# Kernel tuning notes

Measured on AMD Instinct MI355X. Metric: run time of the kernel, lower is better.

The kernel has to match this reference:

```python
"""Hybrid decoder trunk: DEPTH layers, each with four parallel causal token mixers plus a squared-ReLU MLP.

Each layer: h = RMSNorm(x); one combined projection of h gives q/k/v for four mixers
(stick-breaking attention, dilated sliding-window attention, forgetting attention,
differential attention), FoX forget logits and per-branch gate logits. Every branch output
(256 wide) is projected to D_MODEL, the branches are merged by per-channel sigmoid gates, and
one output projection is added to the residual. Then x += W_down relu(W_up RMSNorm(x))^2.
A final RMSNorm is applied. Input x: (BATCH, SEQ, D_MODEL) float32. Output: same shape.
"""
import math
import jax, jax.numpy as jnp
from jax import lax
import numpy as np

D_MODEL = 1024
BATCH = 8
SEQ = 2048
DEPTH = 2

HEAD_DIM = 64
BLOCK_Q = 128
N_SB_HEADS = 4
DIL_PATTERNS = ((128, 1), (512, 4), (2048, 16))
N_DIL_GROUPS = len(DIL_PATTERNS)
N_DIL_HEADS = 4
N_FOX_HEADS = 4
N_DIFF_HEADS = 4
DIFF_QK_DIM = HEAD_DIM // 2
N_BRANCH = 4
BRANCH_WIDTH = 4 * HEAD_DIM
D_FF = 4 * D_MODEL
RMS_EPS = 1e-6
N_ALIBI = N_DIL_GROUPS * N_DIL_HEADS + N_DIFF_HEADS

SB_W = N_SB_HEADS * HEAD_DIM
DIL_W = N_DIL_GROUPS * N_DIL_HEADS * HEAD_DIM
FOX_W = N_FOX_HEADS * HEAD_DIM
DIFF_QK_W = N_DIFF_HEADS * 2 * DIFF_QK_DIM
DIFF_V_W = N_DIFF_HEADS * HEAD_DIM
GATE_W = N_BRANCH * D_MODEL
SPLIT_SIZES = (SB_W,) * 3 + (DIL_W,) * 3 + (FOX_W,) * 3 + (N_FOX_HEADS,) + (DIFF_QK_W, DIFF_QK_W, DIFF_V_W) + (GATE_W,)
D_IN = sum(SPLIT_SIZES)
SPLIT_OFFSETS = tuple(sum(SPLIT_SIZES[:i + 1]) for i in range(len(SPLIT_SIZES) - 1))


def rms_norm(x, g):
    xf = x.astype(jnp.float32)
    y = xf * lax.rsqrt(jnp.mean(xf * xf, axis=-1, keepdims=True) + RMS_EPS)
    return (y * g.astype(jnp.float32)).astype(x.dtype)


def alibi_slopes():
    return jnp.asarray(2.0 ** (-8.0 * np.arange(1, N_ALIBI + 1) / N_ALIBI), dtype=jnp.float32)


def _stick_breaking(q_blk, k, v, dist):
    z = jnp.einsum('bqhd,bshd->bhqs', q_blk, k).astype(jnp.float32) * (HEAD_DIM ** -0.5)
    strict = dist > 0
    log_keep = jnp.where(strict, jax.nn.log_sigmoid(-z), 0.0)
    log_between = lax.cumsum(log_keep, axis=3, reverse=True) - log_keep
    a = jnp.where(strict, jnp.exp(jax.nn.log_sigmoid(z) + log_between), 0.0)
    return jnp.einsum('bhqs,bshd->bqhd', a.astype(v.dtype), v)


def _dilated(q_blk, k, v, t_idx, slopes):
    outs, lses = [], []
    for g, (window, dil) in enumerate(DIL_PATTERNS):
        dists = dil * jnp.arange(window // dil + 1)
        idx = t_idx[:, None] - dists[None, :]
        valid = idx >= 0
        idx = jnp.maximum(idx, 0)
        kg = jnp.take(k[:, :, g], idx, axis=1)
        vg = jnp.take(v[:, :, g], idx, axis=1)
        s = jnp.einsum('bqhd,bqnhd->bhqn', q_blk[:, :, g], kg).astype(jnp.float32) * (HEAD_DIM ** -0.5)
        s = s - slopes[g][:, None, None] * dists.astype(jnp.float32)
        s = jnp.where(valid, s, -jnp.inf)
        lse = jax.nn.logsumexp(s, axis=-1)
        p = jnp.exp(s - lse[..., None])
        outs.append(jnp.einsum('bhqn,bqnhd->bqhd', p.astype(v.dtype), vg))
        lses.append(lse)
    alpha = jax.nn.softmax(jnp.stack(lses, axis=0), axis=0)
    alpha = jnp.transpose(alpha, (0, 1, 3, 2))[..., None]
    return jnp.sum(alpha.astype(v.dtype) * jnp.stack(outs, axis=0), axis=0)


def _forgetting(q_blk, k, v, cum_blk, cum, dist):
    s = jnp.einsum('bqhd,bshd->bhqs', q_blk, k).astype(jnp.float32) * (HEAD_DIM ** -0.5)
    s = s + jnp.transpose(cum_blk, (0, 2, 1))[..., None] - jnp.transpose(cum, (0, 2, 1))[:, :, None, :]
    p = jax.nn.softmax(jnp.where(dist >= 0, s, -jnp.inf), axis=-1)
    return jnp.einsum('bhqs,bshd->bqhd', p.astype(v.dtype), v)


def _differential(q_blk, k, v, dist, slopes, lam):
    s = jnp.einsum('bqhcd,bshcd->bchqs', q_blk, k).astype(jnp.float32) * (DIFF_QK_DIM ** -0.5)
    s = s - slopes[:, None, None] * dist.astype(jnp.float32)
    p = jax.nn.softmax(jnp.where(dist >= 0, s, -jnp.inf), axis=-1)
    w = p[:, 0] - lam * p[:, 1]
    return jnp.einsum('bhqs,bshd->bqhd', w.astype(v.dtype), v)


def _token_mixers(h, w_in, b_forget, lam, diff_g, diff_out_scale, slopes_dil, slopes_diff):
    bsz, seq, _ = h.shape
    proj = h @ w_in
    (qa, ka, va, qb, kb, vb, qc, kc, vc, f_logit, qd, kd, vd, gate_logit) = jnp.split(proj, SPLIT_OFFSETS, axis=-1)
    qa, ka, va = (a.reshape(bsz, seq, N_SB_HEADS, HEAD_DIM) for a in (qa, ka, va))
    qb, kb, vb = (a.reshape(bsz, seq, N_DIL_GROUPS, N_DIL_HEADS, HEAD_DIM) for a in (qb, kb, vb))
    qc, kc, vc = (a.reshape(bsz, seq, N_FOX_HEADS, HEAD_DIM) for a in (qc, kc, vc))
    qd, kd = (a.reshape(bsz, seq, N_DIFF_HEADS, 2, DIFF_QK_DIM) for a in (qd, kd))
    vd = vd.reshape(bsz, seq, N_DIFF_HEADS, HEAD_DIM)
    log_f = jax.nn.log_sigmoid(f_logit.astype(jnp.float32) + b_forget.astype(jnp.float32))
    cum = jnp.cumsum(log_f, axis=1)
    s_idx = jnp.arange(seq)

    def block(q0):
        t_idx = q0 + jnp.arange(BLOCK_Q)
        dist = t_idx[:, None] - s_idx[None, :]
        sl = lambda a: lax.dynamic_slice_in_dim(a, q0, BLOCK_Q, axis=1)
        return (_stick_breaking(sl(qa), ka, va, dist),
                _dilated(sl(qb), kb, vb, t_idx, slopes_dil),
                _forgetting(sl(qc), kc, vc, sl(cum), cum, dist),
                _differential(sl(qd), kd, vd, dist, slopes_diff, lam))

    o_a, o_b, o_c, o_d = lax.map(block, jnp.arange(seq // BLOCK_Q) * BLOCK_Q)
    unblock = lambda o: jnp.moveaxis(o, 0, 1).reshape(bsz, seq, o.shape[3], o.shape[4])
    o_d = rms_norm(unblock(o_d), diff_g) * diff_out_scale
    ys = jnp.stack([unblock(o_a), unblock(o_b), unblock(o_c), o_d], axis=2)
    return ys.reshape(bsz, seq, N_BRANCH, BRANCH_WIDTH), gate_logit


def setup_inputs(seed: int = 0) -> dict:
    key = jax.random.key(seed)
    ks = jax.random.split(key, 16)
    nrm = lambda k, shape, scale: jax.random.normal(k, shape, jnp.float32) * scale
    return {
        'x': nrm(ks[0], (BATCH, SEQ, D_MODEL), 1.0),
        'mix_norm_g': 1.0 + nrm(ks[1], (DEPTH, D_MODEL), 0.05),
        'w_in': nrm(ks[2], (DEPTH, D_MODEL, D_IN), D_MODEL ** -0.5),
        'b_forget': jax.random.uniform(ks[3], (DEPTH, N_FOX_HEADS), jnp.float32, 1.0, 4.0),
        'lambda_q1': nrm(ks[4], (DEPTH, DIFF_QK_DIM), 0.1),
        'lambda_k1': nrm(ks[5], (DEPTH, DIFF_QK_DIM), 0.1),
        'lambda_q2': nrm(ks[6], (DEPTH, DIFF_QK_DIM), 0.1),
        'lambda_k2': nrm(ks[7], (DEPTH, DIFF_QK_DIM), 0.1),
        'diff_norm_g': 1.0 + nrm(ks[8], (DEPTH, HEAD_DIM), 0.05),
        'w_branch': nrm(ks[9], (DEPTH, N_BRANCH, BRANCH_WIDTH, D_MODEL), BRANCH_WIDTH ** -0.5),
        'w_out': nrm(ks[10], (DEPTH, D_MODEL, D_MODEL), D_MODEL ** -0.5),
        'mlp_norm_g': 1.0 + nrm(ks[11], (DEPTH, D_MODEL), 0.05),
        'w_up': nrm(ks[12], (DEPTH, D_MODEL, D_FF), D_MODEL ** -0.5),
        'w_down': nrm(ks[13], (DEPTH, D_FF, D_MODEL), D_FF ** -0.5),
        'final_norm_g': 1.0 + nrm(ks[14], (D_MODEL,), 0.05),
    }


def reference(x, mix_norm_g, w_in, b_forget, lambda_q1, lambda_k1, lambda_q2, lambda_k2, diff_norm_g, w_branch, w_out, mlp_norm_g, w_up, w_down, final_norm_g):
    bsz, seq, _ = x.shape
    slopes = alibi_slopes()
    n0, n1 = N_DIL_HEADS, N_DIL_HEADS + N_DIFF_HEADS
    slopes_dil = jnp.stack([slopes[:n0], slopes[n1:n1 + N_DIL_HEADS], slopes[n1 + N_DIL_HEADS:]], axis=0)
    slopes_diff = slopes[n0:n1]
    for l in range(DEPTH):
        lambda_init = 0.8 - 0.6 * math.exp(-0.3 * l)
        lam = (jnp.exp(jnp.sum(lambda_q1[l].astype(jnp.float32) * lambda_k1[l].astype(jnp.float32)))
               - jnp.exp(jnp.sum(lambda_q2[l].astype(jnp.float32) * lambda_k2[l].astype(jnp.float32))) + lambda_init)
        h = rms_norm(x, mix_norm_g[l])
        ys, gate_logit = _token_mixers(h, w_in[l], b_forget[l], lam, diff_norm_g[l], 1.0 - lambda_init, slopes_dil, slopes_diff)
        branch = jnp.einsum('bsnc,ncd->bsnd', ys, w_branch[l])
        gates = jax.nn.sigmoid(gate_logit.reshape(bsz, seq, N_BRANCH, D_MODEL))
        x = x + jnp.sum(gates * branch, axis=2) @ w_out[l]
        h = rms_norm(x, mlp_norm_g[l])
        x = x + jnp.square(jax.nn.relu(h @ w_up[l])) @ w_down[l]
    return rms_norm(x, final_norm_g)
```

## Files before the change

### kernel.hip

```cpp
#include <hip/hip_runtime.h>
#include <hip/hip_cooperative_groups.h>
#include <cstdio>
#include <cstdint>
namespace cg = cooperative_groups;

#define LAS __attribute__((address_space(3)))
typedef unsigned short bf16_t;
typedef short bf16x8 __attribute__((ext_vector_type(8)));
typedef float f32x4 __attribute__((ext_vector_type(4)));
typedef float f32x16 __attribute__((ext_vector_type(16)));
typedef unsigned u32x4 __attribute__((ext_vector_type(4)));
typedef unsigned u32x2 __attribute__((ext_vector_type(2)));
typedef float f32x2_t __attribute__((ext_vector_type(2)));
typedef __bf16 bf16x2_t __attribute__((ext_vector_type(2)));

constexpr int DM = 1024, BATCH = 8, SEQ = 2048, DEPTH = 2, TOK = BATCH * SEQ, DFF = 4096, DIN = 8708;
constexpr int HT = TOK / 2;
constexpr int NPROJ = 35 * 256;
constexpr int LDQK = 6 * 256;
constexpr int HSEQ = SEQ * 64;
constexpr float LOG2E = 1.4426950408889634f, LN2 = 0.6931471805599453f;
constexpr float RMS_EPS = 1e-6f;

constexpr size_t MiB = 1u << 20;
constexpr size_t WS_CTL = 0, CTL_BYTES = 65536;
constexpr int CW_BAR = 4096;
constexpr size_t WS_SSQ = 1 * MiB;
constexpr size_t WS_WIN = 2 * MiB;
constexpr size_t WS_WUP = WS_WIN, WS_WDN = WS_WIN + 8 * MiB;
constexpr size_t WS_WB = 20 * MiB;
constexpr size_t WS_WOUT = 24 * MiB;
constexpr size_t WS_XB = 26 * MiB;
constexpr size_t WS_MERGED = 58 * MiB;
constexpr size_t WS_YS = 90 * MiB;
constexpr size_t WS_DILO = 106 * MiB;
constexpr size_t WS_LSE = 118 * MiB;
constexpr size_t WS_LSE2 = 118 * MiB + 512 * 1024;
constexpr size_t WS_FL = 119 * MiB + 512 * 1024;
constexpr size_t WS_QK = 120 * MiB;
constexpr size_t WS_KF = 144 * MiB;
constexpr size_t WS_VT = 168 * MiB;
constexpr size_t WS_GATE = 192 * MiB;
constexpr size_t WS_HMLP = 120 * MiB;
constexpr size_t WS_END = 256 * MiB;

constexpr int LDS_BYTES = 147456;
constexpr int NWAVES = 8;

__device__ __forceinline__ unsigned cvtpk(float lo, float hi) { f32x2_t v = {lo, hi}; bf16x2_t b = __builtin_convertvector(v, bf16x2_t); return __builtin_bit_cast(unsigned, b); }
__device__ __forceinline__ float bflo(unsigned w) { return __uint_as_float(w << 16); }
__device__ __forceinline__ float bfhi(unsigned w) { return __uint_as_float(w & 0xffff0000u); }
__device__ __forceinline__ float ex2(float x) { return __builtin_amdgcn_exp2f(x); }
__device__ __forceinline__ float lg2(float x) { return __builtin_amdgcn_logf(x); }
__device__ __forceinline__ float x32_sum(float v) { auto r = __builtin_amdgcn_permlane32_swap(__float_as_uint(v), __float_as_uint(v), false, false); return __uint_as_float(r[0]) + __uint_as_float(r[1]); }
__device__ __forceinline__ float x32_max(float v) { auto r = __builtin_amdgcn_permlane32_swap(__float_as_uint(v), __float_as_uint(v), false, false); return fmaxf(__uint_as_float(r[0]), __uint_as_float(r[1])); }
__device__ __forceinline__ float x32_partner(float v, int hi) { auto r = __builtin_amdgcn_permlane32_swap(__float_as_uint(v), __float_as_uint(v), false, false); return hi ? __uint_as_float(r[0]) : __uint_as_float(r[1]); }
template <int X> __device__ __forceinline__ float swz_xor(float v) { return __uint_as_float((unsigned)__builtin_amdgcn_ds_swizzle((int)__float_as_uint(v), (X << 10) | 0x1f)); }
__device__ __forceinline__ float x16_sum(float v) { return v + swz_xor<16>(v); }
__device__ __forceinline__ float wave_sum(float v) { v += swz_xor<1>(v); v += swz_xor<2>(v); v += swz_xor<4>(v); v += swz_xor<8>(v); v += swz_xor<16>(v); return x32_sum(v); }

namespace pg8 {
constexpr int BM = 256, BK = 64, HALF = 128, HTB = HALF * BK * 2, STAGE_BYTES = 8 * HTB, NXCD = 8, WGM = 8;
__host__ __device__ __forceinline__ int lds_byte(int r, int c) { const int st = (r >> 4) * 2 + (c >> 5), rr = r & 15, cc = c & 31, ob = rr * 64 + cc * 2; return st * 1024 + (ob ^ (((ob >> 9) & 1) << 5)); }
__host__ __device__ __forceinline__ void stage_rc(int b, int& R, int& C) { const int st = b / 1024, sb = b % 1024, swz = sb ^ (((sb >> 9) & 1) << 5); R = (st >> 1) * 16 + swz / 64; C = (st & 1) * 32 + (swz % 64) / 2; }
__host__ __device__ __forceinline__ int perm32(int rho) { const int n = rho >> 4, i = rho & 15; return 8 * (i >> 2) + 4 * n + (i & 3); }

struct Unit { int pm, pn, aux; };
struct Gemm { const bf16_t* A; const bf16_t* Bt; int lda, ldb, K; long a_aux, b_aux; };

struct StaticOrder {
    int nM, nN, nwg, G, c;
    __device__ void init(int M, int N, int G_, int c_) { nM = M / BM; nN = N / BM; nwg = nM * nN; G = G_; c = c_; }
    __device__ bool next(int i, Unit& u) const {
        const long L = (long)i * G + c; if (L >= nwg) return false;
        int wgid = (int)L; { const int q = nwg / NXCD, r = nwg % NXCD, xcd = wgid % NXCD, off = wgid / NXCD; wgid = (xcd < r ? xcd * (q + 1) : r * (q + 1) + (xcd - r) * q) + off; }
        const int nig = WGM * nN, gid = wgid / nig, fm = gid * WGM, gsz = (nM - fm) < WGM ? (nM - fm) : WGM;
        u.pm = fm + ((wgid % nig) % gsz); u.pn = (wgid % nig) / gsz; u.aux = 0; return true;
    }
};
struct BranchOrder {
    int c, G;
    __device__ bool next(int i, Unit& u) const { const int t = c + (i >> 1) * G; if (t >= 256) return false; u.pm = t >> 3; u.pn = t & 7; u.aux = i & 1; return true; }
};

template <class Epi, class Sched, bool ALIGN_EPI>
__device__ __forceinline__ void gemm_phase(LAS unsigned char* lds, const Gemm g, const Sched& S, const Epi& E) {
    int tid_ = threadIdx.x; asm volatile("" : "+v"(tid_));
    const int tid = tid_, wid = __builtin_amdgcn_readfirstlane(tid >> 6), lane = tid & 63, wr = wid >> 2, wc = wid & 3, fr = lane & 15, fq = lane >> 4;
    int nt_ = g.K / BK; asm volatile("" : "+s"(nt_)); const int nt = nt_;
    unsigned voffA[2], voffB[2];
#pragma unroll
    for (int i = 0; i < 2; ++i) { int R, C; stage_rc(tid * 16 + i * 8192, R, C); const int Rb = Epi::PERM ? ((R & ~31) + perm32(R & 31)) : R;
        voffA[i] = (unsigned)(R * g.lda + C) * 2u; voffB[i] = (unsigned)(Rb * g.ldb + C) * 2u; }
    const size_t kstep = (size_t)(BK * 2);
    const size_t hstepA = (size_t)HALF * g.lda * 2, hstepB = (size_t)HALF * g.ldb * 2;
    const size_t tstepA = 2 * hstepA, tstepB = 2 * hstepB;
    const unsigned ldsw = (unsigned)wid * 1024u;
    const int aoff = lds_byte(wr * 64 + fr, fq * 8), boff = lds_byte(wc * 32 + fr, fq * 8);
#define PG8_SA(b, h) (((b) * 2 + (h)) * HTB)
#define PG8_SB(b, h) ((4 + (b) * 2 + (h)) * HTB)
#define PG8_STAGE(bufoff, gbase, voff) do { _Pragma("unroll") for (int _i = 0; _i < 2; ++_i) \
        __builtin_amdgcn_global_load_lds((const unsigned*)((const char*)(gbase) + (voff)[_i]), (LAS unsigned*)(lds + (bufoff) + ldsw + _i * 8192), 16, 0, 0); } while (0)
#define PG8_LDA(dst, b, h) do { _Pragma("unroll") for (int m = 0; m < 4; ++m) _Pragma("unroll") for (int k = 0; k < 2; ++k) dst[m][k] = *(const LAS bf16x8*)(lds + PG8_SA(b, h) + aoff + m * 2048 + k * 1024); } while (0)
#define PG8_LDB(dst, b, h) do { _Pragma("unroll") for (int n = 0; n < 2; ++n) _Pragma("unroll") for (int k = 0; k < 2; ++k) dst[n][k] = *(const LAS bf16x8*)(lds + PG8_SB(b, h) + boff + n * 2048 + k * 1024); } while (0)
#define PG8_MMA(ai, bj, At, Bt) do { __builtin_amdgcn_s_setprio(1); _Pragma("unroll") for (int m = 0; m < 4; ++m) _Pragma("unroll") for (int n = 0; n < 2; ++n) _Pragma("unroll") for (int k = 0; k < 2; ++k) \
        acc[ai][bj][m][n] = __builtin_amdgcn_mfma_f32_16x16x32_bf16(Bt[n][k], At[m][k], acc[ai][bj][m][n], 0, 0, 0); __builtin_amdgcn_s_setprio(0); } while (0)
#define PG8_WAIT_V(n) asm volatile("s_waitcnt vmcnt(" #n ")" ::: "memory")
#define PG8_WAIT_L(n) asm volatile("s_waitcnt lgkmcnt(" #n ")" ::: "memory")
#define PG8_BAR __builtin_amdgcn_s_barrier()
#define PG8_SCHED __builtin_amdgcn_sched_barrier(0)
#define PG8_UA(u) ((const char*)g.A + (size_t)(u).pm * tstepA + (size_t)(u).aux * (size_t)g.a_aux)
#define PG8_UB(u) ((const char*)g.Bt + (size_t)(u).pn * tstepB + (size_t)(u).aux * (size_t)g.b_aux)
    Unit cur, nxt; int ui = 0;
    if (!S.next(0, cur)) return;
    f32x4 acc[2][2][4][2];
#pragma unroll
    for (int a = 0; a < 2; ++a)
#pragma unroll
        for (int b = 0; b < 2; ++b)
#pragma unroll
            for (int m = 0; m < 4; ++m)
#pragma unroll
                for (int n = 0; n < 2; ++n) acc[a][b][m][n] = (f32x4){0.f, 0.f, 0.f, 0.f};
    bf16x8 At[4][2], B0[2][2], B1[2][2];
    const char* cA = PG8_UA(cur); const char* cB = PG8_UB(cur);
    PG8_STAGE(PG8_SB(0, 0), cB, voffB); PG8_STAGE(PG8_SB(0, 1), cB + hstepB, voffB); PG8_STAGE(PG8_SA(0, 0), cA, voffA); PG8_STAGE(PG8_SA(0, 1), cA + hstepA, voffA);
    if (wr == 1) PG8_BAR;
    PG8_WAIT_V(2); PG8_BAR;
    PG8_STAGE(PG8_SB(1, 0), cB + kstep, voffB); PG8_STAGE(PG8_SA(1, 0), cA + kstep, voffA); PG8_STAGE(PG8_SB(1, 1), cB + hstepB + kstep, voffB);
    PG8_WAIT_V(6); PG8_BAR;
    for (;;) {
        const bool has_next = S.next(ui + 1, nxt);
        const char* nA = has_next ? PG8_UA(nxt) : cA; const char* nB = has_next ? PG8_UB(nxt) : cB;
        for (int t = 0; t < nt; t += 2) {
            const bool last = (t == nt - 2);
            const char* a1 = cA + (size_t)(t + 1) * kstep;
            const char* a2 = last ? nA : cA + (size_t)(t + 2) * kstep; const char* b2 = last ? nB : cB + (size_t)(t + 2) * kstep;
            const char* a3 = a2 + kstep; const char* b3 = b2 + kstep;
            PG8_LDB(B0, 0, 0); PG8_LDB(B1, 0, 1); PG8_SCHED; PG8_LDA(At, 0, 0); PG8_STAGE(PG8_SA(1, 1), a1 + hstepA, voffA);
            PG8_WAIT_V(8); PG8_WAIT_L(0); PG8_BAR; PG8_MMA(0, 0, At, B0); PG8_MMA(0, 1, At, B1); PG8_BAR; PG8_SCHED;
            PG8_LDA(At, 0, 1); PG8_STAGE(PG8_SB(0, 0), b2, voffB); PG8_STAGE(PG8_SB(0, 1), b2 + hstepB, voffB); PG8_STAGE(PG8_SA(0, 0), a2, voffA);
            PG8_WAIT_V(8); PG8_WAIT_L(0); PG8_BAR; PG8_MMA(1, 0, At, B0); PG8_MMA(1, 1, At, B1); PG8_BAR; PG8_SCHED;
            PG8_LDB(B0, 1, 0); PG8_LDB(B1, 1, 1); PG8_SCHED; PG8_LDA(At, 1, 0); PG8_STAGE(PG8_SA(0, 1), a2 + hstepA, voffA);
            PG8_WAIT_V(8); PG8_WAIT_L(0); PG8_BAR; PG8_MMA(0, 0, At, B0); PG8_MMA(0, 1, At, B1); PG8_BAR; PG8_SCHED;
            PG8_LDA(At, 1, 1); PG8_STAGE(PG8_SB(1, 0), b3, voffB); PG8_STAGE(PG8_SB(1, 1), b3 + hstepB, voffB); PG8_STAGE(PG8_SA(1, 0), a3, voffA);
            PG8_WAIT_V(8); PG8_WAIT_L(0); PG8_BAR; PG8_MMA(1, 0, At, B0); PG8_MMA(1, 1, At, B1); PG8_BAR; PG8_SCHED;
        }
        if constexpr (ALIGN_EPI) { if (wr == 0) PG8_BAR; }
        { Unit eu = cur; asm volatile("" : "+s"(eu.pm), "+s"(eu.pn), "+s"(eu.aux)); E(acc, eu, wr, wc, fr, fq); }
        if (!has_next) break;
#pragma unroll
        for (int a = 0; a < 2; ++a)
#pragma unroll
            for (int b = 0; b < 2; ++b)
#pragma unroll
                for (int m = 0; m < 4; ++m)
#pragma unroll
                    for (int n = 0; n < 2; ++n) acc[a][b][m][n] = (f32x4){0.f, 0.f, 0.f, 0.f};
        cur = nxt; cA = nA; cB = nB; ++ui;
        if constexpr (ALIGN_EPI) { if (wr == 1) PG8_BAR; }
    }
    PG8_WAIT_V(0);
    if constexpr (!ALIGN_EPI) { if (wr == 0) PG8_BAR; }
    PG8_BAR;
#undef PG8_SA
#undef PG8_SB
#undef PG8_STAGE
#undef PG8_LDA
#undef PG8_LDB
#undef PG8_MMA
#undef PG8_WAIT_V
#undef PG8_WAIT_L
#undef PG8_BAR
#undef PG8_SCHED
#undef PG8_UA
#undef PG8_UB
}

__device__ __forceinline__ float row_rstd(const float* ssq, int row, int fq) {
    const f32x4 a = *(const f32x4*)(ssq + (size_t)row * 16 + 4 * fq);
    float s = (a[0] + a[1]) + (a[2] + a[3]);
    s = x16_sum(s); s = x32_sum(s);
    return __builtin_amdgcn_rsqf(s * (1.0f / DM) + RMS_EPS);
}
__device__ __forceinline__ int pos16(int o) { return 8 * ((o >> 2) & 1) + 4 * (o >> 3) + (o & 3); }

struct EpiProj {
    static constexpr bool PERM = true;
    const float* ssq; int row_base; bf16_t* QK; bf16_t* KF; bf16_t* VT; float* FL; bf16_t* GATE;
    __device__ __forceinline__ void operator()(const f32x4 (&acc)[2][2][4][2], const Unit& u, int wr, int wc, int fr, int fq) const {
        const int pn = u.pn;
        const int lrow0 = u.pm * BM + wr * 64 + fr;
        float rs[2][4];
#pragma unroll
        for (int ai = 0; ai < 2; ++ai)
#pragma unroll
            for (int m = 0; m < 4; ++m) rs[ai][m] = row_rstd(ssq, row_base + lrow0 + ai * HALF + m * 16, fq);
        const int cin = wc * 32 + 8 * fq;
        if (pn >= 19) {
#pragma unroll
            for (int ai = 0; ai < 2; ++ai)
#pragma unroll
                for (int m = 0; m < 4; ++m) { const int lrow = lrow0 + ai * HALF + m * 16; const float s = rs[ai][m];
#pragma unroll
                    for (int bj = 0; bj < 2; ++bj) { const f32x4 v0 = acc[ai][bj][m][0] * s, v1 = acc[ai][bj][m][1] * s;
                        u32x4 w; w.x = cvtpk(v0[0], v0[1]); w.y = cvtpk(v0[2], v0[3]); w.z = cvtpk(v1[0], v1[1]); w.w = cvtpk(v1[2], v1[3]);
                        *(u32x4*)(GATE + (size_t)lrow * 4096 + (pn - 19) * 256 + bj * HALF + cin) = w; } }
        } else if (pn == 18) {
            if (wc == 0 && fq == 0) {
#pragma unroll
                for (int ai = 0; ai < 2; ++ai)
#pragma unroll
                    for (int m = 0; m < 4; ++m) { const int lrow = lrow0 + ai * HALF + m * 16; *(f32x4*)(FL + (size_t)lrow * 4) = acc[ai][0][m][0] * rs[ai][m]; }
            }
        } else if (pn == 2 || (pn >= 9 && pn <= 11) || pn == 14 || pn == 17) {
            int vhb, rsh;
            if (pn == 2) { vhb = 0; rsh = 0; } else if (pn == 14) { vhb = 16; rsh = 0; } else if (pn == 17) { vhb = 20; rsh = 0; } else { const int gI = pn - 9; vhb = 4 + 4 * gI; rsh = 2 * gI; }
            const int slsh = 11 - rsh, rmask = (1 << rsh) - 1;
#pragma unroll
            for (int ai = 0; ai < 2; ++ai)
#pragma unroll
                for (int m = 0; m < 4; ++m) { const int lrow = lrow0 + ai * HALF + m * 16; const float s = rs[ai][m];
                    const int bl = lrow >> 11, t = lrow & (SEQ - 1); int p = ((t & rmask) << slsh) + (t >> rsh); p = (p & ~15) | pos16(p & 15);
                    const int kb = p >> 5, q = p & 31;
                    bf16_t* base = VT + (size_t)(bl * 24 + vhb) * HSEQ + (size_t)kb * 2048 + (q >> 4) * 512 + ((q >> 3) & 1) * 256 + (q & 7);
#pragma unroll
                    for (int bj = 0; bj < 2; ++bj) { const int c0 = bj * HALF + cin;
                        bf16_t* bp = base + (size_t)(c0 >> 6) * HSEQ + ((c0 >> 5) & 1) * 1024 + (c0 & 31) * 8;
                        const f32x4 v0 = acc[ai][bj][m][0] * s, v1 = acc[ai][bj][m][1] * s;
                        const unsigned w0 = cvtpk(v0[0], v0[1]), w1 = cvtpk(v0[2], v0[3]), w2 = cvtpk(v1[0], v1[1]), w3 = cvtpk(v1[2], v1[3]);
                        bp[0 * 8] = (bf16_t)(w0 & 0xffff); bp[1 * 8] = (bf16_t)(w0 >> 16); bp[2 * 8] = (bf16_t)(w1 & 0xffff); bp[3 * 8] = (bf16_t)(w1 >> 16);
                        bp[4 * 8] = (bf16_t)(w2 & 0xffff); bp[5 * 8] = (bf16_t)(w2 >> 16); bp[6 * 8] = (bf16_t)(w3 & 0xffff); bp[7 * 8] = (bf16_t)(w3 >> 16); } }
        } else {
            const bool isK = (pn == 1) || (pn >= 6 && pn <= 8) || pn == 13 || pn == 16;
            int slot = 0, khb = 0, rsh = 0;
            if (pn <= 1) { slot = 0; khb = 0; } else if (pn <= 8) { const int gI = (pn - 3) % 3; rsh = 2 * gI; slot = 1 + gI; khb = 4 + 4 * gI; } else if (pn <= 13) { slot = 4; khb = 16; } else { slot = 5; khb = 20; }
            const int slsh = 11 - rsh, rmask = (1 << rsh) - 1;
#pragma unroll
            for (int ai = 0; ai < 2; ++ai)
#pragma unroll
                for (int m = 0; m < 4; ++m) { const int lrow = lrow0 + ai * HALF + m * 16; const float s = rs[ai][m];
                    const int bl = lrow >> 11, t = lrow & (SEQ - 1); const int p = ((t & rmask) << slsh) + (t >> rsh);
#pragma unroll
                    for (int bj = 0; bj < 2; ++bj) { const f32x4 v0 = acc[ai][bj][m][0] * s, v1 = acc[ai][bj][m][1] * s;
                        u32x4 w; w.x = cvtpk(v0[0], v0[1]); w.y = cvtpk(v0[2], v0[3]); w.z = cvtpk(v1[0], v1[1]); w.w = cvtpk(v1[2], v1[3]);
                        const int c0 = bj * HALF + cin;
                        if (isK) { const int dcol = c0 & 63;
                            *(u32x4*)(KF + (size_t)(bl * 24 + khb + (c0 >> 6)) * HSEQ + (size_t)(p >> 5) * 2048 + (dcol >> 4) * 512 + (((dcol >> 3) & 1) * 32 + (p & 31)) * 8) = w; }
                        else *(u32x4*)(QK + (size_t)(bl * SEQ + p) * LDQK + slot * 256 + c0) = w; } }
        }
    }
};

struct EpiBranch {
    static constexpr bool PERM = true;
    const bf16_t* GATE; bf16_t* MERGED; int row_base;
    __device__ __forceinline__ static float sg(float g) { return __builtin_amdgcn_rcpf(1.0f + ex2(-g * LOG2E)); }
    __device__ __forceinline__ static u32x4 mix(const u32x4 ga, const u32x4 gb, const u32x4 ow, const f32x4 a0, const f32x4 a1, const f32x4 b0, const f32x4 b1) {
        const float o0 = sg(bflo(ga.x)) * a0[0] + sg(bflo(gb.x)) * b0[0] + bflo(ow.x), o1 = sg(bfhi(ga.x)) * a0[1] + sg(bfhi(gb.x)) * b0[1] + bfhi(ow.x);
        const float o2 = sg(bflo(ga.y)) * a0[2] + sg(bflo(gb.y)) * b0[2] + bflo(ow.y), o3 = sg(bfhi(ga.y)) * a0[3] + sg(bfhi(gb.y)) * b0[3] + bfhi(ow.y);
        const float o4 = sg(bflo(ga.z)) * a1[0] + sg(bflo(gb.z)) * b1[0] + bflo(ow.z), o5 = sg(bfhi(ga.z)) * a1[1] + sg(bfhi(gb.z)) * b1[1] + bfhi(ow.z);
        const float o6 = sg(bflo(ga.w)) * a1[2] + sg(bflo(gb.w)) * b1[2] + bflo(ow.w), o7 = sg(bfhi(ga.w)) * a1[3] + sg(bfhi(gb.w)) * b1[3] + bfhi(ow.w);
        u32x4 w; w.x = cvtpk(o0, o1); w.y = cvtpk(o2, o3); w.z = cvtpk(o4, o5); w.w = cvtpk(o6, o7); return w;
    }
    __device__ __forceinline__ void operator()(const f32x4 (&acc)[2][2][4][2], const Unit& u, int wr, int wc, int fr, int fq) const {
        const int p = u.aux; const int lrow0 = u.pm * BM + wr * 64 + fr; const int d0 = u.pn * 128 + wc * 32 + 8 * fq;
        const bf16_t* gbase = GATE + (size_t)lrow0 * 4096 + (2 * p) * 1024 + d0; bf16_t* mbase = MERGED + (size_t)(row_base + lrow0) * DM + d0;
        const u32x4 zero = {0u, 0u, 0u, 0u};
#pragma unroll
        for (int ai = 0; ai < 2; ++ai)
#pragma unroll
            for (int mp = 0; mp < 2; ++mp) {
                u32x4 ga[2], gb[2], ow[2];
#pragma unroll
                for (int mm = 0; mm < 2; ++mm) { const size_t ro = (size_t)(ai * HALF + (2 * mp + mm) * 16);
                    ga[mm] = *(const u32x4*)(gbase + ro * 4096); gb[mm] = *(const u32x4*)(gbase + ro * 4096 + 1024);
                    ow[mm] = zero; if (p > 0) ow[mm] = *(const u32x4*)(mbase + ro * DM); }
#pragma unroll
                for (int mm = 0; mm < 2; ++mm) { const int m = 2 * mp + mm; const size_t ro = (size_t)(ai * HALF + m * 16);
                    *(u32x4*)(mbase + ro * DM) = mix(ga[mm], gb[mm], ow[mm], acc[ai][0][m][0], acc[ai][0][m][1], acc[ai][1][m][0], acc[ai][1][m][1]); }
                asm volatile("" ::: "memory");
            }
    }
};

struct EpiResid {
    static constexpr bool PERM = true;
    const float* Xin; float* X; bf16_t* XB; float* ssq;
    __device__ __forceinline__ void operator()(const f32x4 (&acc)[2][2][4][2], const Unit& u, int wr, int wc, int fr, int fq) const {
        const int row0 = u.pm * BM + wr * 64 + fr; const int col0 = u.pn * BM + wc * 32 + 8 * fq;
#pragma unroll
        for (int ai = 0; ai < 2; ++ai)
#pragma unroll
            for (int m = 0; m < 4; ++m) { const int row = row0 + ai * HALF + m * 16; float sq = 0.f;
#pragma unroll
                for (int bj = 0; bj < 2; ++bj) { const int col = col0 + bj * HALF; f32x4* xp = (f32x4*)(X + (size_t)row * DM + col); const f32x4* xi = (const f32x4*)(Xin + (size_t)row * DM + col);
                    const f32x4 x0 = xi[0] + acc[ai][bj][m][0], x1 = xi[1] + acc[ai][bj][m][1];
                    xp[0] = x0; xp[1] = x1;
                    u32x4 w; w.x = cvtpk(x0[0], x0[1]); w.y = cvtpk(x0[2], x0[3]); w.z = cvtpk(x1[0], x1[1]); w.w = cvtpk(x1[2], x1[3]);
                    *(u32x4*)(XB + (size_t)row * DM + col) = w;
                    sq += (x0[0] * x0[0] + x0[1] * x0[1]) + (x0[2] * x0[2] + x0[3] * x0[3]) + (x1[0] * x1[0] + x1[1] * x1[1]) + (x1[2] * x1[2] + x1[3] * x1[3]); }
                sq = x16_sum(sq); sq = x32_sum(sq);
                if (fq == 0) ssq[(size_t)row * 16 + u.pn * 4 + wc] = sq; if (m & 1) asm volatile("" ::: "memory"); }
    }
};

struct EpiUp {
    static constexpr bool PERM = true;
    const float* ssq; bf16_t* H;
    __device__ __forceinline__ void operator()(const f32x4 (&acc)[2][2][4][2], const Unit& u, int wr, int wc, int fr, int fq) const {
        const int row0 = u.pm * BM + wr * 64 + fr; const int col0 = u.pn * BM + wc * 32 + 8 * fq;
        float rs[2][4];
#pragma unroll
        for (int ai = 0; ai < 2; ++ai)
#pragma unroll
            for (int m = 0; m < 4; ++m) rs[ai][m] = row_rstd(ssq, row0 + ai * HALF + m * 16, fq);
#pragma unroll
        for (int ai = 0; ai < 2; ++ai)
#pragma unroll
            for (int m = 0; m < 4; ++m) { const int row = row0 + ai * HALF + m * 16; const float s = rs[ai][m];
#pragma unroll
                for (int bj = 0; bj < 2; ++bj) { f32x4 v0 = acc[ai][bj][m][0] * s, v1 = acc[ai][bj][m][1] * s;
#pragma unroll
                    for (int i = 0; i < 4; ++i) { const float a = fmaxf(v0[i], 0.f), b = fmaxf(v1[i], 0.f); v0[i] = a * a; v1[i] = b * b; }
                    u32x4 w; w.x = cvtpk(v0[0], v0[1]); w.y = cvtpk(v0[2], v0[3]); w.z = cvtpk(v1[0], v1[1]); w.w = cvtpk(v1[2], v1[3]);
                    *(u32x4*)(H + (size_t)row * DFF + col0 + bj * HALF) = w; } }
    }
};
}

__device__ __forceinline__ int win_src(int n) {
    if (n < 3840) return n;
    if (n < 4608) return n + 4;
    if (n < 4864) return (n - 4608 < 4) ? 3840 + (n - 4608) : -1;
    return n - 4864 + 4612;
}
template <int CMAP>
__device__ __forceinline__ void transpose_item(const float* W, int K, int N, int Nsrc, const float* gain, bf16_t* WT, LAS float* scr, int item, int lane) {
    const int nblk = N / 32, kb = item / nblk, nb = item % nblk, k0 = 64 * kb, n0 = 32 * nb;
    const int n = n0 + (lane & 31); const int src = CMAP ? win_src(n) : n;
    const bool live = (src >= 0); const float* wp = W + (size_t)(k0 + (lane >> 5)) * Nsrc + (live ? src : 0); const float* gp = gain ? gain + k0 + (lane >> 5) : nullptr;
    float wv[32];
#pragma unroll
    for (int i = 0; i < 32; ++i) wv[i] = wp[(size_t)(2 * i) * Nsrc];
#pragma unroll
    for (int i = 0; i < 32; ++i) { float v = live ? wv[i] : 0.f; if (gp) v *= gp[2 * i]; scr[(2 * i + (lane >> 5)) * 33 + (lane & 31)] = v; }
    asm volatile("s_waitcnt lgkmcnt(0)" ::: "memory");
    const int c = lane & 7;
#pragma unroll
    for (int j = 0; j < 4; ++j) { const int nn = (lane >> 3) + 8 * j; const LAS float* s = scr + (8 * c) * 33 + nn;
        u32x4 o; o.x = cvtpk(s[0 * 33], s[1 * 33]); o.y = cvtpk(s[2 * 33], s[3 * 33]); o.z = cvtpk(s[4 * 33], s[5 * 33]); o.w = cvtpk(s[6 * 33], s[7 * 33]);
        *(u32x4*)(WT + (size_t)(n0 + nn) * K + k0 + 8 * c) = o; }
    asm volatile("s_waitcnt lgkmcnt(0)" ::: "memory");
}

__device__ __forceinline__ void branch_item(const float* Wn, int n, bf16_t* WBP, LAS float* scr, int item, int lane) {
    const int kb = item >> 5, nb = item & 31, k0 = 64 * kb, n0 = 32 * nb;
    const float* wp = Wn + (size_t)(k0 + (lane >> 5)) * DM + n0 + (lane & 31);
    float wv[32];
#pragma unroll
    for (int i = 0; i < 32; ++i) wv[i] = wp[(size_t)(2 * i) * DM];
#pragma unroll
    for (int i = 0; i < 32; ++i) scr[(2 * i + (lane >> 5)) * 33 + (lane & 31)] = wv[i];
    asm volatile("s_waitcnt lgkmcnt(0)" ::: "memory");
    const int c = lane & 7, bj = n & 1, pair = n >> 1;
    const u32x4 zero = {0u, 0u, 0u, 0u};
#pragma unroll
    for (int j = 0; j < 4; ++j) { const int nn = (lane >> 3) + 8 * j; const LAS float* sp = scr + (8 * c) * 33 + nn; const int d = n0 + nn;
        u32x4 o; o.x = cvtpk(sp[0 * 33], sp[1 * 33]); o.y = cvtpk(sp[2 * 33], sp[3 * 33]); o.z = cvtpk(sp[4 * 33], sp[5 * 33]); o.w = cvtpk(sp[6 * 33], sp[7 * 33]);
        bf16_t* row = WBP + ((size_t)((pair * 8 + (d >> 7)) * 256 + bj * 128 + (d & 127))) * 512 + k0 + 8 * c;
        *(u32x4*)(row + 256 * bj) = o; *(u32x4*)(row + 256 * (1 - bj)) = zero; }
    asm volatile("s_waitcnt lgkmcnt(0)" ::: "memory");
}

#define MFMA32(a, b, c) __builtin_amdgcn_mfma_f32_32x32x16_bf16((a), (b), (c), 0, 0, 0)
__device__ __forceinline__ bf16x8 ld16(const bf16_t* p) { return *(const bf16x8*)p; }
__device__ __forceinline__ bf16x8 pack8(const f32x16& s, int b) { u32x4 w; w.x = cvtpk(s[b], s[b + 1]); w.y = cvtpk(s[b + 2], s[b + 3]); w.z = cvtpk(s[b + 4], s[b + 5]); w.w = cvtpk(s[b + 6], s[b + 7]); return __builtin_bit_cast(bf16x8, w); }
__device__ __forceinline__ int crow(int r, int hi) { return (r & 3) + 8 * (r >> 2) + 4 * hi; }
__device__ __forceinline__ void store_o(bf16_t* orow, const f32x16& o0, const f32x16& o1, int hi) {
#pragma unroll
    for (int g = 0; g < 4; ++g) {
        u32x2 a; a.x = cvtpk(o0[4 * g], o0[4 * g + 1]); a.y = cvtpk(o0[4 * g + 2], o0[4 * g + 3]); *(u32x2*)(orow + 8 * g + 4 * hi) = a;
        u32x2 b; b.x = cvtpk(o1[4 * g], o1[4 * g + 1]); b.y = cvtpk(o1[4 * g + 2], o1[4 * g + 3]); *(u32x2*)(orow + 32 + 8 * g + 4 * hi) = b; }
}

struct KFrag { bf16x8 k[4]; };
struct VFrag { bf16x8 v[4]; };
__device__ __forceinline__ void k_load(KFrag& f, const bf16_t* Kh, int kb, int lane) {
    const bf16_t* kp = Kh + (size_t)kb * 2048 + lane * 8;
#pragma unroll
    for (int ds = 0; ds < 4; ++ds) f.k[ds] = ld16(kp + ds * 512);
}
__device__ __forceinline__ void v_load(VFrag& f, const bf16_t* Vh, int kb, int lane) {
    const bf16_t* vp = Vh + (size_t)kb * 2048 + lane * 8;
    f.v[0] = ld16(vp); f.v[1] = ld16(vp + 512); f.v[2] = ld16(vp + 1024); f.v[3] = ld16(vp + 1536);
}
__device__ __forceinline__ void q_load(bf16x8 (&qf)[4], const bf16_t* Qs, int qb, int r32, int hi) {
    const bf16_t* qp = Qs + (size_t)(qb * 32 + r32) * LDQK + hi * 8;
#pragma unroll
    for (int ds = 0; ds < 4; ++ds) qf[ds] = ld16(qp + ds * 16);
}

template <int MODE, bool MASK, int NDS>
__device__ __forceinline__ void sm_step(const bf16x8 (&ck)[NDS], const bf16x8 (&qf)[NDS], const VFrag& cv, float slope2, const LAS float* cl, int kb, int d0,
                                        float& m, float& l, f32x16& o0, f32x16& o1, int hi) {
    constexpr float SC2 = ((MODE == 2) ? 0.17677669529663687f : 0.125f) * LOG2E;
    f32x16 s;
#pragma unroll
    for (int i = 0; i < 16; ++i) s[i] = 0.f;
#pragma unroll
    for (int ds = 0; ds < NDS; ++ds) s = MFMA32(ck[ds], qf[ds], s);
#define KC(r) (((r) & 3) + 8 * ((r) >> 2))
    int dh = d0 - 4 * hi; asm volatile("" : "+v"(dh));
    float sl = slope2; asm volatile("" : "+v"(sl));
    const LAS float* clk = cl + 33 * kb + 4 * hi; if (MODE == 0) asm volatile("" : "+v"(clk));
    const float base = (MODE == 0) ? 0.f : -sl * (float)dh;
#pragma unroll
    for (int r = 0; r < 16; ++r) {
        float v = (MODE == 0) ? fmaf(s[r], SC2, clk[KC(r)]) : fmaf(s[r], SC2, sl * (float)KC(r));
        if (MASK) { const int dist = dh - KC(r); const bool valid = (MODE == 1) ? ((unsigned)dist <= 128u) : (dist >= 0); v = valid ? v : -INFINITY; }
        s[r] = v;
    }
#undef KC
    float mt = fmaxf(fmaxf(s[0], s[1]), fmaxf(s[2], s[3]));
#pragma unroll
    for (int r = 4; r < 16; r += 4) mt = fmaxf(mt, fmaxf(fmaxf(s[r], s[r + 1]), fmaxf(s[r + 2], s[r + 3])));
    mt = x32_max(mt + base);
    const float mn = fmaxf(m, mt), alpha = ex2(m - mn), c = mn - base;
    float ps = 0.f;
#pragma unroll
    for (int r = 0; r < 16; ++r) { const float p = ex2(s[r] - c); s[r] = p; ps += p; }
    l = l * alpha + ps; m = mn;
#pragma unroll
    for (int i = 0; i < 16; ++i) { o0[i] *= alpha; o1[i] *= alpha; }
    const bf16x8 pf0 = pack8(s, 0), pf1 = pack8(s, 8);
    o0 = MFMA32(cv.v[0], pf0, o0); o0 = MFMA32(cv.v[1], pf1, o0); o1 = MFMA32(cv.v[2], pf0, o1); o1 = MFMA32(cv.v[3], pf1, o1);
}
template <int MODE>
__device__ __forceinline__ void sm_unit(const bf16_t* Qs, const bf16_t* Ks, const bf16_t* VTs, int qb, int kb_hi, int kb_lo, float slope2, const LAS float* cl,
                                        f32x16& o0, f32x16& o1, float& m_out, float& l_out, int lane) {
    const int r32 = lane & 31, hi = lane >> 5;
    constexpr int NDS = (MODE == 2) ? 2 : 4;
    bf16x8 qf[NDS];
    { const bf16_t* qp = Qs + (size_t)(qb * 32 + r32) * LDQK + hi * 8;
#pragma unroll
      for (int ds = 0; ds < NDS; ++ds) qf[ds] = ld16(qp + ds * 16); }
    bf16x8 nk[NDS];
    { const bf16_t* kp = Ks + (size_t)kb_hi * 2048 + lane * 8;
#pragma unroll
      for (int ds = 0; ds < NDS; ++ds) nk[ds] = ld16(kp + ds * 512); }
    float m = -INFINITY, l = 0.f;
#pragma unroll
    for (int i = 0; i < 16; ++i) { o0[i] = 0.f; o1[i] = 0.f; }
    for (int kb = kb_hi; kb >= kb_lo; --kb) {
        bf16x8 ck[NDS];
#pragma unroll
// ... 267 lines not shown
#pragma unroll 8
                                for (int i = 0; i < 32; ++i) { const float y = fp[4 * i] + bf; const float lf = fminf(y, 0.f) - __logf(1.0f + __expf(-fabsf(y))); run += lf; cl[33 * lane + i] = run; }
                            }
                            float incl = run;
#pragma unroll
                            for (int o_ = 1; o_ < 64; o_ <<= 1) { const float tt = __uint_as_float((unsigned)__builtin_amdgcn_ds_bpermute((lane - o_) << 2, (int)__float_as_uint(incl))); if (lane >= o_) incl += tt; }
                            const float excl = incl - run;
                            if (lane <= kb_hi) {
#pragma unroll 8
                                for (int i = 0; i < 32; ++i) cl[33 * lane + i] = -(cl[33 * lane + i] + excl) * LOG2E;
                            }
                            asm volatile("s_waitcnt lgkmcnt(0)" ::: "memory");
                            sm_unit64<0>(QK + rowb * LDQK + 4 * 256 + h * 64, KF + (size_t)(b * 24 + 16 + h) * HSEQ, VT + (size_t)(b * 24 + 16 + h) * HSEQ, Q, kb_hi, kb_lo, 0.f, cl, o, m, l, lane);
                            asm volatile("s_waitcnt lgkmcnt(0)" ::: "memory");
                            slot = chunk;
                        } else {
                            const float slope = exp2f(-8.0f * (float)(5 + h) / 16.0f);
                            sm_unit64<2>(QK + rowb * LDQK + 5 * 256 + h * 64 + type3 * 32, KF + (size_t)(b * 24 + 20 + h) * HSEQ + type3 * 1024, VT + (size_t)(b * 24 + 20 + h) * HSEQ, Q, kb_hi, kb_lo, slope * LOG2E, nullptr, o, m, l, lane);
                            slot = 2 + 2 * type3 + chunk;
                        }
#pragma unroll
                        for (int i = 0; i < 2; ++i) {
                            const int t = (2 * Q + i) * 32 + r32;
                            bf16_t* dst;
                            if (type3 == 2) dst = chunk ? SCRB + (rowb + t) * 256 + h * 64 : YS + (rowb + t) * DM + 512 + h * 64;
                            else dst = (type3 == 0 && chunk == 0) ? YS + (rowb + t) * DM + 768 + h * 64 : SCRB + (size_t)(2 * type3 + chunk) * HT * 256 + (rowb + t) * 256 + h * 64;
                            const float inv = 1.0f / l[i];
#pragma unroll
                            for (int k = 0; k < 16; ++k) { o[i][0][k] *= inv; o[i][1][k] *= inv; }
                            store_o(dst, o[i][0], o[i][1], hi);
                            if (hi == 0) LSE2[(rowb + t) * 24 + h * 6 + slot] = m[i] + lg2(l[i]);
                        }
                    } else if (idx < 3328) {
                        const int i1 = idx - 2304, qb = 63 - (i1 >> 4), bh = i1 & 15, b = bh >> 2, h = bh & 3;
                        const size_t rowb = (size_t)b * SEQ; const int t = qb * 32 + r32;
                        f32x16 o0, o1;
                        sb_unit(QK + rowb * LDQK + 0 * 256 + h * 64, KF + (size_t)(b * 24 + h) * HSEQ, VT + (size_t)(b * 24 + h) * HSEQ, qb, o0, o1, lane);
                        store_o(YS + (rowb + t) * DM + 0 * 256 + h * 64, o0, o1, hi);
                    } else {
                        const int i2 = idx - 3328, j = i2 & 63, gh = (i2 >> 6) % 12, b = i2 / 768, gI = gh >> 2, h = gh & 3;
                        const int rsh = 2 * gI, r = 1 << rsh, sl = SEQ >> rsh, nubsh = 6 - rsh, rho = j >> nubsh, ub = j & ((1 << nubsh) - 1);
                        const int sidx = (gI == 0) ? h : (gI == 1 ? 8 + h : 12 + h);
                        const float slope = exp2f(-8.0f * (float)(sidx + 1) / 16.0f);
                        const size_t rowb = (size_t)b * SEQ + (size_t)rho * sl;
                        f32x16 o0, o1; float m, l;
                        const int kb_lo = (ub - 4 > 0) ? ub - 4 : 0;
                        sm_unit<1>(QK + rowb * LDQK + (1 + gI) * 256 + h * 64, KF + (size_t)(b * 24 + 4 + 4 * gI + h) * HSEQ + (size_t)rho * sl * 64,
                                   VT + (size_t)(b * 24 + 4 + 4 * gI + h) * HSEQ + (size_t)rho * sl * 64, ub, ub, kb_lo, slope * (float)r * LOG2E, nullptr, o0, o1, m, l, lane);
                        const float inv = 1.0f / l;
#pragma unroll
                        for (int i = 0; i < 16; ++i) { o0[i] *= inv; o1[i] *= inv; }
                        const int u = ub * 32 + r32; const size_t tok = (size_t)b * SEQ + (size_t)u * r + rho;
                        store_o(DILO + tok * 768 + gI * 256 + h * 64, o0, o1, hi);
                        if (hi == 0) LSE[tok * 12 + gI * 4 + h] = (m + lg2(l)) * LN2;
                    }
                }
            }
#endif
            GSYNC();
            {
                PHASE_VARS();
                const float lam_init = (layer == 0) ? 0.2f : 0.35550906759093115f;
                float lam;
                { const float a = (lane < 32) ? PP->lq1[layer * 32 + lane] * PP->lk1[layer * 32 + lane] : 0.f, b = (lane < 32) ? PP->lq2[layer * 32 + lane] * PP->lk2[layer * 32 + lane] : 0.f;
                  lam = __expf(wave_sum(a)) - __expf(wave_sum(b)) + lam_init; }
                bf16_t* YS = (bf16_t*)(ws + WS_YS); const bf16_t* DILO = (const bf16_t*)(ws + WS_DILO); const float* LSE = (const float*)(ws + WS_LSE);
                const bf16_t* SCRB = (const bf16_t*)(ws + WS_MERGED) + (size_t)(half * HT) * DM; const float* LSE2 = (const float*)(ws + WS_LSE2);
                const int h = lane >> 4, dq = (lane & 15) * 4;
                const f32x4 dgv = *(const f32x4*)(PP->diff_g + layer * 64 + dq);
                for (int row = gw; row < HT; row += NGW) {
                    const bool split = ((row & (SEQ - 1)) >> 5) >= 32;
                    {
                        const float l0 = LSE[(size_t)row * 12 + h], l1 = LSE[(size_t)row * 12 + 4 + h], l2 = LSE[(size_t)row * 12 + 8 + h];
                        const float mx = fmaxf(l0, fmaxf(l1, l2)); const float e0 = __expf(l0 - mx), e1 = __expf(l1 - mx), e2 = __expf(l2 - mx); const float inv = 1.0f / (e0 + e1 + e2);
                        const u32x2 a = *(const u32x2*)(DILO + (size_t)row * 768 + 4 * lane), b = *(const u32x2*)(DILO + (size_t)row * 768 + 256 + 4 * lane), c = *(const u32x2*)(DILO + (size_t)row * 768 + 512 + 4 * lane);
                        const float w0 = e0 * inv, w1 = e1 * inv, w2 = e2 * inv;
                        u32x2 o; o.x = cvtpk(w0 * bflo(a.x) + w1 * bflo(b.x) + w2 * bflo(c.x), w0 * bfhi(a.x) + w1 * bfhi(b.x) + w2 * bfhi(c.x));
                        o.y = cvtpk(w0 * bflo(a.y) + w1 * bflo(b.y) + w2 * bflo(c.y), w0 * bfhi(a.y) + w1 * bfhi(b.y) + w2 * bfhi(c.y));
                        *(u32x2*)(YS + (size_t)row * DM + 256 + 4 * lane) = o;
                    }
                    const float* ls = LSE2 + (size_t)row * 24 + h * 6;
                    const u32x2 f0 = *(const u32x2*)(YS + (size_t)row * DM + 512 + 4 * lane), a0 = *(const u32x2*)(YS + (size_t)row * DM + 768 + 4 * lane);
                    const u32x2 b0 = *(const u32x2*)(SCRB + (size_t)2 * HT * 256 + (size_t)row * 256 + 4 * lane);
                    float fv[4] = {bflo(f0.x), bfhi(f0.x), bflo(f0.y), bfhi(f0.y)}, av[4] = {bflo(a0.x), bfhi(a0.x), bflo(a0.y), bfhi(a0.y)}, bv[4] = {bflo(b0.x), bfhi(b0.x), bflo(b0.y), bfhi(b0.y)};
                    if (split) {
                        const u32x2 f1 = *(const u32x2*)(SCRB + (size_t)row * 256 + 4 * lane), a1 = *(const u32x2*)(SCRB + (size_t)1 * HT * 256 + (size_t)row * 256 + 4 * lane), b1 = *(const u32x2*)(SCRB + (size_t)3 * HT * 256 + (size_t)row * 256 + 4 * lane);
                        const float lf0 = ls[0], lf1 = ls[1], la0 = ls[2], la1 = ls[3], lb0 = ls[4], lb1 = ls[5];
                        { const float mx = fmaxf(lf0, lf1), e0 = ex2(lf0 - mx), e1 = ex2(lf1 - mx), inv = 1.0f / (e0 + e1), w0 = e0 * inv, w1 = e1 * inv;
                          fv[0] = w0 * fv[0] + w1 * bflo(f1.x); fv[1] = w0 * fv[1] + w1 * bfhi(f1.x); fv[2] = w0 * fv[2] + w1 * bflo(f1.y); fv[3] = w0 * fv[3] + w1 * bfhi(f1.y); }
                        { const float mx = fmaxf(la0, la1), e0 = ex2(la0 - mx), e1 = ex2(la1 - mx), inv = 1.0f / (e0 + e1), w0 = e0 * inv, w1 = e1 * inv;
                          av[0] = w0 * av[0] + w1 * bflo(a1.x); av[1] = w0 * av[1] + w1 * bfhi(a1.x); av[2] = w0 * av[2] + w1 * bflo(a1.y); av[3] = w0 * av[3] + w1 * bfhi(a1.y); }
                        { const float mx = fmaxf(lb0, lb1), e0 = ex2(lb0 - mx), e1 = ex2(lb1 - mx), inv = 1.0f / (e0 + e1), w0 = e0 * inv, w1 = e1 * inv;
                          bv[0] = w0 * bv[0] + w1 * bflo(b1.x); bv[1] = w0 * bv[1] + w1 * bfhi(b1.x); bv[2] = w0 * bv[2] + w1 * bflo(b1.y); bv[3] = w0 * bv[3] + w1 * bfhi(b1.y); }
                        u32x2 fo; fo.x = cvtpk(fv[0], fv[1]); fo.y = cvtpk(fv[2], fv[3]);
                        *(u32x2*)(YS + (size_t)row * DM + 512 + 4 * lane) = fo;
                    }
                    float dv[4]; float ss = 0.f;
#pragma unroll
                    for (int i = 0; i < 4; ++i) { dv[i] = av[i] - lam * bv[i]; ss += dv[i] * dv[i]; }
                    ss += swz_xor<1>(ss); ss += swz_xor<2>(ss); ss += swz_xor<4>(ss); ss += swz_xor<8>(ss);
                    const float rn = __builtin_amdgcn_rsqf(ss * (1.0f / 64.0f) + RMS_EPS) * (1.0f - lam_init);
                    u32x2 dout; dout.x = cvtpk(dv[0] * rn * dgv[0], dv[1] * rn * dgv[1]); dout.y = cvtpk(dv[2] * rn * dgv[2], dv[3] * rn * dgv[3]);
                    *(u32x2*)(YS + (size_t)row * DM + 768 + 4 * lane) = dout;
                }
            }
            GSYNC();
#ifndef NO_P3
            for (int rep = 0; rep < REP_P3; ++rep) {
                PHASE_VARS();
                pg8::Gemm g{(const bf16_t*)(ws + WS_YS), (const bf16_t*)(ws + WS_WB), DM, 512, 512, 512 * 2, (long)8 * 256 * 512 * 2};
                pg8::BranchOrder S{bx, G};
                pg8::EpiBranch E{(const bf16_t*)(ws + WS_GATE), (bf16_t*)(ws + WS_MERGED), half * HT};
                pg8::gemm_phase<pg8::EpiBranch, pg8::BranchOrder, true>(lds, g, S, E);
            }
#endif
            GSYNC();
        }
#ifndef NO_P4
        for (int rep = 0; rep < REP_CONV; ++rep) {
            PHASE_VARS();
            bf16_t* WUP = (bf16_t*)(ws + WS_WUP); bf16_t* WDN = (bf16_t*)(ws + WS_WDN);
            const float* wu = PP->w_up + (size_t)layer * DM * DFF; const float* wd = PP->w_down + (size_t)layer * DFF * DM; const float* mg = PP->mlp_g + (size_t)layer * DM;
            constexpr int I_U = (DM / 64) * (DFF / 32), I_D = (DFF / 64) * (DM / 32);
            for (int it = gw; it < I_U + I_D; it += NGW) {
                if (it < I_U) transpose_item<0>(wu, DM, DFF, DFF, mg, WUP, scr, it, lane);
                else transpose_item<0>(wd, DFF, DM, DM, nullptr, WDN, scr, it - I_U, lane);
            }
            __syncthreads();
        }
        {
            PHASE_VARS();
            pg8::Gemm g{(const bf16_t*)(ws + WS_MERGED), (const bf16_t*)(ws + WS_WOUT), DM, DM, DM, 0, 0};
            pg8::StaticOrder S; S.init(TOK, DM, G, bx);
            pg8::EpiResid E{(layer == 0) ? PP->x : (const float*)PP->out, PP->out, (bf16_t*)(ws + WS_XB), (float*)(ws + WS_SSQ)};
            pg8::gemm_phase<pg8::EpiResid, pg8::StaticOrder, false>(lds, g, S, E);
        }
#endif
        GSYNC();
#ifndef NO_P5
        for (int rep = 0; rep < REP_P5; ++rep) {
            PHASE_VARS();
            pg8::Gemm g{(const bf16_t*)(ws + WS_XB), (const bf16_t*)(ws + WS_WUP), DM, DM, DM, 0, 0};
            pg8::StaticOrder S; S.init(TOK, DFF, G, bx);
            pg8::EpiUp E{(const float*)(ws + WS_SSQ), (bf16_t*)(ws + WS_HMLP)};
            pg8::gemm_phase<pg8::EpiUp, pg8::StaticOrder, true>(lds, g, S, E);
        }
#endif
        GSYNC();
#ifndef NO_P6
        {
            PHASE_VARS();
            pg8::Gemm g{(const bf16_t*)(ws + WS_HMLP), (const bf16_t*)(ws + WS_WDN), DFF, DFF, DFF, 0, 0};
            pg8::StaticOrder S; S.init(TOK, DM, G, bx);
            pg8::EpiResid E{(const float*)PP->out, PP->out, (bf16_t*)(ws + WS_XB), (float*)(ws + WS_SSQ)};
            pg8::gemm_phase<pg8::EpiResid, pg8::StaticOrder, false>(lds, g, S, E);
        }
#endif
        GSYNC();
    }
    {
        PHASE_VARS();
        float* X = PP->out;
        for (int row = gw; row < TOK; row += NGW) {
            f32x4* xo = (f32x4*)(X + (size_t)row * DM) + lane; const f32x4* gp = (const f32x4*)PP->final_g + lane;
            f32x4 v[4]; float s = 0.f;
#pragma unroll
            for (int j = 0; j < 4; ++j) { v[j] = xo[64 * j]; s += (v[j][0] * v[j][0] + v[j][1] * v[j][1]) + (v[j][2] * v[j][2] + v[j][3] * v[j][3]); }
            const float rstd = __builtin_amdgcn_rsqf(wave_sum(s) * (1.0f / DM) + RMS_EPS);
#pragma unroll
            for (int j = 0; j < 4; ++j) xo[64 * j] = v[j] * rstd * gp[64 * j];
        }
    }
}

extern "C" void kernel_launch(void* const* d_in, const int* in_sizes, int n_in, void* d_out, int out_size, void* d_ws, size_t ws_size, hipStream_t stream) {
    static int grid = 0;
    if (grid == 0) {
        if (n_in != 15 || in_sizes[0] != TOK * DM || out_size != TOK * DM || ws_size < WS_END) { fprintf(stderr, "kernel_launch: unexpected shapes / workspace (n_in %d, ws %zu)\n", n_in, ws_size); grid = -1; return; }
        int dev = 0, cus = 0, per_cu = 0;
        hipGetDevice(&dev); hipDeviceGetAttribute(&cus, hipDeviceAttributeMultiprocessorCount, dev);
        hipFuncSetAttribute((const void*)fwd_mega, hipFuncAttributeMaxDynamicSharedMemorySize, LDS_BYTES);
        hipOccupancyMaxActiveBlocksPerMultiprocessor(&per_cu, (const void*)fwd_mega, NWAVES * 64, LDS_BYTES);
        (void)hipGetLastError();
        if (per_cu < 1) per_cu = 1;
        grid = cus;
        if (grid > 256) grid = 256;
        if (grid % 8 != 0) { fprintf(stderr, "kernel_launch: the per-XCD work queues need a grid that is a multiple of 8 (got %d)\n", grid); grid = -1; return; }
    }
    if (grid < 0) return;
    hipMemsetAsync((char*)d_ws + WS_CTL, 0, CTL_BYTES, stream);
    Params p{};
    p.x = (const float*)d_in[0]; p.mix_g = (const float*)d_in[1]; p.w_in = (const float*)d_in[2]; p.b_forget = (const float*)d_in[3];
    p.lq1 = (const float*)d_in[4]; p.lk1 = (const float*)d_in[5]; p.lq2 = (const float*)d_in[6]; p.lk2 = (const float*)d_in[7];
    p.diff_g = (const float*)d_in[8]; p.w_branch = (const float*)d_in[9]; p.w_out = (const float*)d_in[10]; p.mlp_g = (const float*)d_in[11];
    p.w_up = (const float*)d_in[12]; p.w_down = (const float*)d_in[13]; p.final_g = (const float*)d_in[14];
    p.out = (float*)d_out; p.ws = (unsigned char*)d_ws;
    void* args[] = {&p};
    hipError_t e = hipLaunchCooperativeKernel((const void*)fwd_mega, dim3(grid), dim3(NWAVES * 64), args, LDS_BYTES, stream);
    if (e != hipSuccess) fprintf(stderr, "cooperative launch failed: %s (grid %d)\n", hipGetErrorString(e), grid);
}
```

Measured before the change: 2.016 ms.

## Fuse final RMSNorm into last down-projection epilogue with per-row-panel counters

In the last layer's W_down GEMM, the epilogue adds the residual, publishes per-tile row sum-of-squares, then spins on a per-row-panel atomic counter until all 32 column tiles of that panel have reported. It then applies the final RMSNorm directly from registers and writes the output. This removes the trailing grid barrier and the separate read-normalize-write pass over the output. It relies on every contributing tile being co-resident (only enabled when the grid is 256), risks spin-wait stalls, and includes a bounded-spin fallback that could silently produce wrong results.

```diff
diff --git a/kernel.hip b/kernel.hip
--- a/kernel.hip
+++ b/kernel.hip
@@ -24,7 +24,7 @@
 
 constexpr size_t MiB = 1u << 20;
 constexpr size_t WS_CTL = 0, CTL_BYTES = 65536;
-constexpr int CW_BAR = 4096;
+constexpr int CW_BAR = 4096, CW_PANEL = 8192;
 constexpr size_t WS_SSQ = 1 * MiB;
 constexpr size_t WS_WIN = 2 * MiB;
 constexpr size_t WS_WUP = WS_WIN, WS_WDN = WS_WIN + 8 * MiB;
@@ -302,6 +302,47 @@
                     sq += (x0[0] * x0[0] + x0[1] * x0[1]) + (x0[2] * x0[2] + x0[3] * x0[3]) + (x1[0] * x1[0] + x1[1] * x1[1]) + (x1[2] * x1[2] + x1[3] * x1[3]); }
                 sq = x16_sum(sq); sq = x32_sum(sq);
                 if (fq == 0) ssq[(size_t)row * 16 + u.pn * 4 + wc] = sq; if (m & 1) asm volatile("" ::: "memory"); }
+    }
+};
+
+struct EpiFinal {
+    static constexpr bool PERM = true;
+    const float* X; float* out; float* ssq; const float* gfin; unsigned* cnt;
+    __device__ __forceinline__ void operator()(f32x4 (&acc)[2][2][4][2], const Unit& u, int wr, int wc, int fr, int fq) const {
+        const int row0 = u.pm * BM + wr * 64 + fr; const int col0 = u.pn * BM + wc * 32 + 8 * fq;
+#pragma unroll
+        for (int ai = 0; ai < 2; ++ai)
+#pragma unroll
+            for (int m = 0; m < 4; ++m) { const int row = row0 + ai * HALF + m * 16; float sq = 0.f;
+#pragma unroll
+                for (int bj = 0; bj < 2; ++bj) { const f32x4* xi = (const f32x4*)(X + (size_t)row * DM + col0 + bj * HALF);
+                    const f32x4 x0 = xi[0] + acc[ai][bj][m][0], x1 = xi[1] + acc[ai][bj][m][1];
+                    acc[ai][bj][m][0] = x0; acc[ai][bj][m][1] = x1;
+                    sq += (x0[0] * x0[0] + x0[1] * x0[1]) + (x0[2] * x0[2] + x0[3] * x0[3]) + (x1[0] * x1[0] + x1[1] * x1[1]) + (x1[2] * x1[2] + x1[3] * x1[3]); }
+                sq = x16_sum(sq); sq = x32_sum(sq);
+                if (fq == 0) __hip_atomic_store(ssq + (size_t)row * 16 + u.pn * 4 + wc, sq, __ATOMIC_RELAXED, __HIP_MEMORY_SCOPE_AGENT);
+                if (m & 1) asm volatile("" ::: "memory"); }
+        asm volatile("s_waitcnt vmcnt(0)" ::: "memory");
+        unsigned* c = cnt + 64 * u.pm;
+        if ((fr | fq) == 0) {
+            __hip_atomic_fetch_add(c, 1u, __ATOMIC_RELAXED, __HIP_MEMORY_SCOPE_AGENT);
+            unsigned sp = 0;
+            while (__hip_atomic_load(c, __ATOMIC_RELAXED, __HIP_MEMORY_SCOPE_AGENT) < 32u) { __builtin_amdgcn_s_sleep(2); if (++sp > (1u << 22)) break; }
+        }
+        __builtin_amdgcn_fence(__ATOMIC_ACQUIRE, "agent");
+        asm volatile("s_waitcnt vmcnt(0)" ::: "memory");
+        float rs[2][4];
+#pragma unroll
+        for (int ai = 0; ai < 2; ++ai)
+#pragma unroll
+            for (int m = 0; m < 4; ++m) rs[ai][m] = row_rstd(ssq, row0 + ai * HALF + m * 16, fq);
+#pragma unroll
+        for (int bj = 0; bj < 2; ++bj) { const f32x4 g0 = *(const f32x4*)(gfin + col0 + bj * HALF), g1 = *(const f32x4*)(gfin + col0 + bj * HALF + 4);
+#pragma unroll
+            for (int ai = 0; ai < 2; ++ai)
+#pragma unroll
+                for (int m = 0; m < 4; ++m) { const int row = row0 + ai * HALF + m * 16; f32x4* op = (f32x4*)(out + (size_t)row * DM + col0 + bj * HALF);
+                    op[0] = acc[ai][bj][m][0] * rs[ai][m] * g0; op[1] = acc[ai][bj][m][1] * rs[ai][m] * g1; } }
     }
 };
 
@@ -875,12 +916,18 @@
             PHASE_VARS();
             pg8::Gemm g{(const bf16_t*)(ws + WS_HMLP), (const bf16_t*)(ws + WS_WDN), DFF, DFF, DFF, 0, 0};
             pg8::StaticOrder S; S.init(TOK, DM, G, bx);
-            pg8::EpiResid E{(const float*)PP->out, PP->out, (bf16_t*)(ws + WS_XB), (float*)(ws + WS_SSQ)};
-            pg8::gemm_phase<pg8::EpiResid, pg8::StaticOrder, false>(lds, g, S, E);
-        }
-#endif
-        GSYNC();
-    }
+            if (layer == DEPTH - 1 && G == 256) {
+                pg8::EpiFinal E{(const float*)PP->out, PP->out, (float*)(ws + WS_SSQ), PP->final_g, (unsigned*)(ws + WS_CTL) + CW_PANEL};
+                pg8::gemm_phase<pg8::EpiFinal, pg8::StaticOrder, true>(lds, g, S, E);
+            } else {
+                pg8::EpiResid E{(const float*)PP->out, PP->out, (bf16_t*)(ws + WS_XB), (float*)(ws + WS_SSQ)};
+                pg8::gemm_phase<pg8::EpiResid, pg8::StaticOrder, false>(lds, g, S, E);
+            }
+        }
+#endif
+        if (layer < DEPTH - 1 || gridDim.x != 256) GSYNC();
+    }
+    if (gridDim.x != 256)
     {
         PHASE_VARS();
         float* X = PP->out;
```

Result: no change. 2.010 ms (-0.3%).
